# Performance work log

Measured on AMD Instinct MI355X. Metric: run time of the kernel, lower is better.

## Reference

```python
"""One layer of a chunk-causal hybrid streaming-encoder trunk (Griffin-style parallel gated merge).

Inputs:
  x    (BATCH, SEQ, D_MODEL)        residual stream
  mem  (BATCH, MEM_TOKENS, D_MODEL) fixed memory tokens (shared by all layers)
  per-layer parameters, each with a leading DEPTH axis.
Output:
  (BATCH, SEQ, D_MODEL)

Layer:  h = RMSNorm(x)
        u = h @ w_in   (single combined projection, columns partitioned into
                        [rnn x | rnn gate | q | k | v | attn gate | mem q | mem gate | merge gates])
        A: causal depthwise conv(4) -> RG-LRU (associative scan), times SiLU gate
        B: chunked band attention (own chunk + 8 previous chunks), QK-norm,
           learned clipped relative-position bias, times SiLU gate
        M: cross-attention into RMSNorm(mem), QK-norm, times SiLU gate
        y = sum_b sigmoid(gate_b) * (branch_b @ w_proj_b);   x + y @ w_out
"""
import jax, jax.numpy as jnp
from jax import lax
import numpy as np

D_MODEL = 1024
BATCH = 16
SEQ = 4096
DEPTH = 1

CHUNK = 64
N_PAST_CHUNKS = 8
BAND_CHUNKS = N_PAST_CHUNKS + 1
D_RNN = 1024
RNN_BLOCKS = 8
RNN_BLOCK_DIM = D_RNN // RNN_BLOCKS
CONV_WIDTH = 4
LRU_C = 8.0
ATT_HEADS = 8
ATT_HEAD_DIM = 128
D_ATT = ATT_HEADS * ATT_HEAD_DIM
MAX_REL = 256
MEM_TOKENS = 256
MEM_HEADS = 4
MEM_HEAD_DIM = 256
D_MEM = MEM_HEADS * MEM_HEAD_DIM
N_BRANCHES = 3
D_IN = 2 * D_RNN + 4 * D_ATT + 2 * D_MEM + N_BRANCHES * D_MODEL
EPS = 1e-6
NEG_INF = -1e30


def _rmsnorm(x, g):
    xf = x.astype(jnp.float32)
    y = xf * lax.rsqrt(jnp.mean(xf * xf, axis=-1, keepdims=True) + EPS)
    return (y * g.astype(jnp.float32)).astype(x.dtype)


def _split_columns(u):
    sizes = (D_RNN, D_RNN, D_ATT, D_ATT, D_ATT, D_ATT, D_MEM, D_MEM, N_BRANCHES * D_MODEL)
    points = [int(p) for p in np.cumsum(sizes)[:-1]]
    return jnp.split(u, points, axis=-1)


def _rglru_branch(xr, conv_w, conv_b, wa, ba, wx, bx, lam):
    B, S, _ = xr.shape
    xc = lax.conv_general_dilated(
        xr, conv_w[:, None, :], window_strides=(1,), padding=[(CONV_WIDTH - 1, 0)],
        dimension_numbers=("NWC", "WIO", "NWC"), feature_group_count=D_RNN) + conv_b
    xb = xc.reshape(B, S, RNN_BLOCKS, RNN_BLOCK_DIM)
    r = jax.nn.sigmoid(jnp.einsum("bsni,nij->bsnj", xb, wa).reshape(B, S, D_RNN) + ba)
    i = jax.nn.sigmoid(jnp.einsum("bsni,nij->bsnj", xb, wx).reshape(B, S, D_RNN) + bx)
    log_a = -LRU_C * r.astype(jnp.float32) * jax.nn.softplus(-lam.astype(jnp.float32))
    a = jnp.exp(log_a)
    b = jnp.sqrt(-jnp.expm1(2.0 * log_a)) * (i * xc).astype(jnp.float32)

    def combine(left, right):
        a1, b1 = left
        a2, b2 = right
        return a1 * a2, a2 * b1 + b2

    _, h = lax.associative_scan(combine, (a, b), axis=1)
    return h.astype(xr.dtype)


def _chunk_band_attention(q, k, v, q_norm_g, k_norm_g, rel_bias):
    B, S, _ = q.shape
    n_chunks = S // CHUNK
    past = N_PAST_CHUNKS * CHUNK
    band = BAND_CHUNKS * CHUNK
    q = _rmsnorm(q.reshape(B, S, ATT_HEADS, ATT_HEAD_DIM), q_norm_g)
    k = _rmsnorm(k.reshape(B, S, ATT_HEADS, ATT_HEAD_DIM), k_norm_g)
    v = v.reshape(B, S, ATT_HEADS, ATT_HEAD_DIM)
    kp = jnp.pad(k, ((0, 0), (past, 0), (0, 0), (0, 0)))
    vp = jnp.pad(v, ((0, 0), (past, 0), (0, 0), (0, 0)))
    dist = jnp.arange(CHUNK)[:, None] + past - jnp.arange(band)[None, :]
    bias = rel_bias[:, jnp.clip(dist, -MAX_REL, MAX_REL) + MAX_REL].astype(jnp.float32)
    scale = ATT_HEAD_DIM ** -0.5

    def one_chunk(c):
        start = c * CHUNK
        qc = lax.dynamic_slice_in_dim(q, start, CHUNK, axis=1)
        kc = lax.dynamic_slice_in_dim(kp, start, band, axis=1)
        vc = lax.dynamic_slice_in_dim(vp, start, band, axis=1)
        s = jnp.einsum("bqhd,bkhd->bhqk", qc, kc).astype(jnp.float32) * scale + bias
        kpos = start - past + jnp.arange(band)
        s = jnp.where(kpos[None, None, None, :] >= 0, s, NEG_INF)
        p = jax.nn.softmax(s, axis=-1).astype(vc.dtype)
        return jnp.einsum("bhqk,bkhd->bqhd", p, vc)

    o = lax.map(one_chunk, jnp.arange(n_chunks))
    return o.transpose(1, 0, 2, 3, 4).reshape(B, S, D_ATT)


def _memory_attention(qm, mem_n, w_mem_kv, q_norm_g, k_norm_g):
    B, S, _ = qm.shape
    M = mem_n.shape[1]
    q = _rmsnorm(qm.reshape(B, S, MEM_HEADS, MEM_HEAD_DIM), q_norm_g)
    km, vm = jnp.split(mem_n @ w_mem_kv, 2, axis=-1)
    k = _rmsnorm(km.reshape(B, M, MEM_HEADS, MEM_HEAD_DIM), k_norm_g)
    v = vm.reshape(B, M, MEM_HEADS, MEM_HEAD_DIM)
    s = jnp.einsum("bshd,bmhd->bhsm", q, k).astype(jnp.float32) * (MEM_HEAD_DIM ** -0.5)
    p = jax.nn.softmax(s, axis=-1).astype(v.dtype)
    return jnp.einsum("bhsm,bmhd->bshd", p, v).reshape(B, S, D_MEM)


def _layer(x, mem, norm_g, mem_norm_g, w_in, b_merge, conv_w, conv_b, lru_wa, lru_ba,
           lru_wx, lru_bx, lru_lambda, q_norm_g, k_norm_g, rel_bias, w_mem_kv,
           mem_q_norm_g, mem_k_norm_g, w_proj_rnn, w_proj_att, w_proj_mem, w_out):
    B, S, _ = x.shape
    h = _rmsnorm(x, norm_g)
    xr, gr, q, k, v, ga, qm, gm, gmerge = _split_columns(h @ w_in)
    y_rnn = (_rglru_branch(xr, conv_w, conv_b, lru_wa, lru_ba, lru_wx, lru_bx, lru_lambda)
             * jax.nn.silu(gr)) @ w_proj_rnn
    y_att = (_chunk_band_attention(q, k, v, q_norm_g, k_norm_g, rel_bias)
             * jax.nn.silu(ga)) @ w_proj_att
    y_mem = (_memory_attention(qm, _rmsnorm(mem, mem_norm_g), w_mem_kv, mem_q_norm_g, mem_k_norm_g)
             * jax.nn.silu(gm)) @ w_proj_mem
    g = jax.nn.sigmoid(gmerge + b_merge).reshape(B, S, N_BRANCHES, D_MODEL)
    y = g[:, :, 0] * y_rnn + g[:, :, 1] * y_att + g[:, :, 2] * y_mem
    return x + y @ w_out


def setup_inputs(seed: int = 0) -> dict:
    key = jax.random.key(seed)
    ks = jax.random.split(key, 24)
    f32 = jnp.float32

    def nrm(k, shape, scale):
        return jax.random.normal(k, (DEPTH,) + shape, f32) * scale

    a8 = jax.random.uniform(ks[12], (DEPTH, D_RNN), f32, 0.9, 0.999)
    a = a8 ** (1.0 / LRU_C)
    lru_lambda = jnp.log(a) - jnp.log1p(-a)
    return {
        "x": jax.random.normal(ks[0], (BATCH, SEQ, D_MODEL), f32),
        "mem": jax.random.normal(ks[1], (BATCH, MEM_TOKENS, D_MODEL), f32),
        "norm_g": 1.0 + nrm(ks[2], (D_MODEL,), 0.05),
        "mem_norm_g": 1.0 + nrm(ks[3], (D_MODEL,), 0.05),
        "w_in": nrm(ks[4], (D_MODEL, D_IN), D_MODEL ** -0.5),
        "b_merge": nrm(ks[5], (N_BRANCHES * D_MODEL,), 0.01),
        "conv_w": nrm(ks[6], (CONV_WIDTH, D_RNN), CONV_WIDTH ** -0.5),
        "conv_b": nrm(ks[7], (D_RNN,), 0.01),
        "lru_wa": nrm(ks[8], (RNN_BLOCKS, RNN_BLOCK_DIM, RNN_BLOCK_DIM), RNN_BLOCK_DIM ** -0.5),
        "lru_ba": nrm(ks[9], (D_RNN,), 0.01),
        "lru_wx": nrm(ks[10], (RNN_BLOCKS, RNN_BLOCK_DIM, RNN_BLOCK_DIM), RNN_BLOCK_DIM ** -0.5),
        "lru_bx": nrm(ks[11], (D_RNN,), 0.01),
        "lru_lambda": lru_lambda,
        "q_norm_g": 1.0 + nrm(ks[13], (ATT_HEAD_DIM,), 0.05),
        "k_norm_g": 1.0 + nrm(ks[14], (ATT_HEAD_DIM,), 0.05),
        "rel_bias": nrm(ks[15], (ATT_HEADS, 2 * MAX_REL + 1), 0.1),
        "w_mem_kv": nrm(ks[16], (D_MODEL, 2 * D_MEM), D_MODEL ** -0.5),
        "mem_q_norm_g": 1.0 + nrm(ks[17], (MEM_HEAD_DIM,), 0.05),
        "mem_k_norm_g": 1.0 + nrm(ks[18], (MEM_HEAD_DIM,), 0.05),
        "w_proj_rnn": nrm(ks[19], (D_RNN, D_MODEL), D_RNN ** -0.5),
        "w_proj_att": nrm(ks[20], (D_ATT, D_MODEL), D_ATT ** -0.5),
        "w_proj_mem": nrm(ks[21], (D_MEM, D_MODEL), D_MEM ** -0.5),
        "w_out": nrm(ks[22], (D_MODEL, D_MODEL), D_MODEL ** -0.5),
    }


def reference(x, mem, norm_g, mem_norm_g, w_in, b_merge, conv_w, conv_b, lru_wa, lru_ba,
              lru_wx, lru_bx, lru_lambda, q_norm_g, k_norm_g, rel_bias, w_mem_kv,
              mem_q_norm_g, mem_k_norm_g, w_proj_rnn, w_proj_att, w_proj_mem, w_out):
    for l in range(DEPTH):
        x = _layer(x, mem, norm_g[l], mem_norm_g[l], w_in[l], b_merge[l], conv_w[l], conv_b[l],
                   lru_wa[l], lru_ba[l], lru_wx[l], lru_bx[l], lru_lambda[l], q_norm_g[l],
                   k_norm_g[l], rel_bias[l], w_mem_kv[l], mem_q_norm_g[l], mem_k_norm_g[l],
                   w_proj_rnn[l], w_proj_att[l], w_proj_mem[l], w_out[l])
    return x
```

## Files before the change

### kernel.hip

```cpp
#include <hip/hip_runtime.h>
#include <hip/hip_cooperative_groups.h>
#include <cstdio>
#include <cstddef>
namespace cg = cooperative_groups;

#define DI __device__ __forceinline__
typedef unsigned short u16;
using bf16x8 = __attribute__((ext_vector_type(8))) short;
using f32x4  = __attribute__((ext_vector_type(4))) float;
using f32x16 = __attribute__((ext_vector_type(16))) float;
using u32x4  = __attribute__((ext_vector_type(4))) unsigned;

constexpr int SEQ = 4096;
constexpr int GB = 4;
constexpr int NPASS = 4;
constexpr int TOK = GB * SEQ;
constexpr int SMEM_BYTES = 147456;
constexpr int T_TR = 2816 + 1024 + 512 + 64;
constexpr int T_ROWS = 8192 + 512;
constexpr float EPS = 1e-6f;

constexpr unsigned long long ACT = (unsigned long long)TOK * 1024 * 2;
constexpr unsigned long long OFF_wt_in = 0ull;
constexpr unsigned long long OFF_wt_prnn = OFF_wt_in + ((11264ull*1024*2 + 255ull) & ~255ull);
constexpr unsigned long long OFF_wt_patt = OFF_wt_prnn + ((1024ull*1024*2 + 255ull) & ~255ull);
constexpr unsigned long long OFF_wt_pmem = OFF_wt_patt + ((1024ull*1024*2 + 255ull) & ~255ull);
constexpr unsigned long long OFF_wt_out = OFF_wt_pmem + ((1024ull*1024*2 + 255ull) & ~255ull);
constexpr unsigned long long OFF_wt_memkv = OFF_wt_out + ((1024ull*1024*2 + 255ull) & ~255ull);
constexpr unsigned long long OFF_wt_a = OFF_wt_memkv + ((2048ull*1024*2 + 255ull) & ~255ull);
constexpr unsigned long long OFF_wt_x = OFF_wt_a + ((8ull*128*128*2 + 255ull) & ~255ull);
constexpr unsigned long long OFF_h = OFF_wt_x + ((8ull*128*128*2 + 255ull) & ~255ull);
constexpr unsigned long long OFF_mem_n = OFF_h + ((65536ull*1024*2 + 255ull) & ~255ull);
constexpr unsigned long long OFF_memk = OFF_mem_n + ((4096ull*1024*2 + 255ull) & ~255ull);
constexpr unsigned long long OFF_memvt = OFF_memk + ((4096ull*1024*2 + 255ull) & ~255ull);
constexpr unsigned long long OFF_xr = OFF_memvt + ((4096ull*1024*2 + 255ull) & ~255ull);
constexpr unsigned long long OFF_grs = OFF_xr + ((ACT + 255ull) & ~255ull);
constexpr unsigned long long OFF_qn = OFF_grs + ((ACT + 255ull) & ~255ull);
constexpr unsigned long long OFF_kn = OFF_qn + ((ACT + 255ull) & ~255ull);
constexpr unsigned long long OFF_vt = OFF_kn + ((ACT + 255ull) & ~255ull);
constexpr unsigned long long OFF_gas = OFF_vt + ((ACT + 255ull) & ~255ull);
constexpr unsigned long long OFF_qm = OFF_gas + ((ACT + 255ull) & ~255ull);
constexpr unsigned long long OFF_gms = OFF_qm + ((ACT + 255ull) & ~255ull);
constexpr unsigned long long OFF_gsig = OFF_gms + ((ACT + 255ull) & ~255ull);
constexpr unsigned long long OFF_hloc = OFF_gsig + ((ACT*3 + 255ull) & ~255ull);
constexpr unsigned long long OFF_cuma = OFF_hloc + ((ACT*2 + 255ull) & ~255ull);
constexpr unsigned long long OFF_chA = OFF_cuma + ((ACT*2 + 255ull) & ~255ull);
constexpr unsigned long long OFF_chH = OFF_chA + (((unsigned long long)GB*64*1024*4 + 255ull) & ~255ull);
constexpr unsigned long long OFF_rnn_g = OFF_chH + (((unsigned long long)GB*64*1024*4 + 255ull) & ~255ull);
constexpr unsigned long long OFF_att_g = OFF_rnn_g + ((ACT + 255ull) & ~255ull);
constexpr unsigned long long OFF_mem_g = OFF_att_g + ((ACT + 255ull) & ~255ull);
constexpr unsigned long long OFF_y = OFF_mem_g + ((ACT + 255ull) & ~255ull);
constexpr unsigned long long OFF_bar = OFF_y + ((ACT + 255ull) & ~255ull);
constexpr unsigned long long WS_NEED = OFF_bar + 256ull;
DI unsigned char* oq(unsigned char* w) { asm volatile("" : "+s"(w)); return w; }
struct Params {
  const float *x, *mem, *norm_g, *mem_norm_g, *w_in, *b_merge, *conv_w, *conv_b, *lru_wa, *lru_ba, *lru_wx, *lru_bx,
      *lru_lambda, *q_norm_g, *k_norm_g, *rel_bias, *w_mem_kv, *mem_q_norm_g, *mem_k_norm_g, *w_proj_rnn, *w_proj_att,
      *w_proj_mem, *w_out;
  float* out;
  unsigned char* ws;
  int step_lo, step_hi;
  DI u16* wt_in() const { return (u16*)(ws + OFF_wt_in); }
  DI u16* wt_prnn() const { return (u16*)(ws + OFF_wt_prnn); }
  DI u16* wt_patt() const { return (u16*)(ws + OFF_wt_patt); }
  DI u16* wt_pmem() const { return (u16*)(ws + OFF_wt_pmem); }
  DI u16* wt_out() const { return (u16*)(ws + OFF_wt_out); }
  DI u16* wt_memkv() const { return (u16*)(ws + OFF_wt_memkv); }
  DI u16* wt_a() const { return (u16*)(ws + OFF_wt_a); }
  DI u16* wt_x() const { return (u16*)(ws + OFF_wt_x); }
  DI u16* h() const { return (u16*)(ws + OFF_h); }
  DI u16* mem_n() const { return (u16*)(ws + OFF_mem_n); }
  DI u16* memk() const { return (u16*)(ws + OFF_memk); }
  DI u16* memvt() const { return (u16*)(ws + OFF_memvt); }
  DI u16* xr() const { return (u16*)(ws + OFF_xr); }
  DI u16* grs() const { return (u16*)(ws + OFF_grs); }
  DI u16* qn() const { return (u16*)(ws + OFF_qn); }
  DI u16* kn() const { return (u16*)(ws + OFF_kn); }
  DI u16* vt() const { return (u16*)(ws + OFF_vt); }
  DI u16* gas() const { return (u16*)(ws + OFF_gas); }
  DI u16* qm() const { return (u16*)(ws + OFF_qm); }
  DI u16* gms() const { return (u16*)(ws + OFF_gms); }
  DI u16* gsig() const { return (u16*)(ws + OFF_gsig); }
  DI u16* hloc() const { return (u16*)(ws + OFF_hloc); }
  DI float* ytmp() const { return (float*)(ws + OFF_hloc); }
  DI u16* cuma() const { return (u16*)(ws + OFF_cuma); }
  DI float* chA() const { return (float*)(ws + OFF_chA); }
  DI float* chH() const { return (float*)(ws + OFF_chH); }
  DI u16* rnn_g() const { return (u16*)(ws + OFF_rnn_g); }
  DI u16* att_g() const { return (u16*)(ws + OFF_att_g); }
  DI u16* mem_g() const { return (u16*)(ws + OFF_mem_g); }
  DI u16* y() const { return (u16*)(ws + OFF_y); }
};

DI void fast_barrier(unsigned* ctr, unsigned target) {
  asm volatile("s_waitcnt vmcnt(0)" ::: "memory");
  __syncthreads();
  if (__builtin_amdgcn_workitem_id_x() == 0) {
    __builtin_amdgcn_fence(__ATOMIC_RELEASE, "agent");
    asm volatile("s_waitcnt vmcnt(0)" ::: "memory");
    (void)__hip_atomic_fetch_add(ctr, 1u, __ATOMIC_RELAXED, __HIP_MEMORY_SCOPE_AGENT);
    unsigned sp = 0;
    while (__hip_atomic_load(ctr, __ATOMIC_RELAXED, __HIP_MEMORY_SCOPE_AGENT) < target) {
      __builtin_amdgcn_s_sleep(1);
      if (++sp > (1u << 24)) break;
    }
    __builtin_amdgcn_fence(__ATOMIC_ACQUIRE, "agent");
    asm volatile("s_waitcnt vmcnt(0)" ::: "memory");
  }
  __syncthreads();
}
DI int get_tid() { int t = __builtin_amdgcn_workitem_id_x(); asm volatile("" : "+v"(t)); return t; }
typedef float f32x2_t __attribute__((ext_vector_type(2)));
typedef __bf16 bf16x2_t __attribute__((ext_vector_type(2)));
DI unsigned pack2(float a, float b) { f32x2_t v = {a, b}; return __builtin_bit_cast(unsigned, __builtin_convertvector(v, bf16x2_t)); }
DI u16 f2bf(float x) { return (u16)(pack2(x, x) & 0xffffu); }
DI float bf2f(u16 b) { return __uint_as_float(((unsigned)b) << 16); }
DI float sigm(float v) { return __builtin_amdgcn_rcpf(1.f + __builtin_amdgcn_exp2f(-1.4426950408889634f * v)); }
DI float silu(float v) { return v * sigm(v); }
DI uint4 pack8(const float* v) { uint4 r; r.x = pack2(v[0], v[1]); r.y = pack2(v[2], v[3]); r.z = pack2(v[4], v[5]); r.w = pack2(v[6], v[7]); return r; }
DI void unpack8(uint4 r, float* v) {
  v[0] = __uint_as_float(r.x << 16); v[1] = __uint_as_float(r.x & 0xffff0000u);
  v[2] = __uint_as_float(r.y << 16); v[3] = __uint_as_float(r.y & 0xffff0000u);
  v[4] = __uint_as_float(r.z << 16); v[5] = __uint_as_float(r.z & 0xffff0000u);
  v[6] = __uint_as_float(r.w << 16); v[7] = __uint_as_float(r.w & 0xffff0000u);
}

template <bool PANEL>
DI void transpose_tile(const float* __restrict__ src, int R, int C, u16* __restrict__ dst, int tr, int tc, float* tile) {
  const int tid = get_tid();
  __syncthreads();
#pragma unroll
  for (int i = 0; i < 2; ++i) {
    const int r = (tid >> 4) + 32 * i, c4 = (tid & 15) * 4;
    const float4 v = *(const float4*)(src + (size_t)(tr * 64 + r) * C + tc * 64 + c4);
    tile[r * 65 + c4 + 0] = v.x; tile[r * 65 + c4 + 1] = v.y; tile[r * 65 + c4 + 2] = v.z; tile[r * 65 + c4 + 3] = v.w;
  }
  __syncthreads();
  {
    const int c = tid >> 3, r8 = (tid & 7) * 8;
    float v[8];
#pragma unroll
    for (int j = 0; j < 8; ++j) v[j] = tile[(r8 + j) * 65 + c];
    if (PANEL) *(uint4*)(dst + ((size_t)tr * C + tc * 64 + c) * 64 + r8) = pack8(v);
    else *(uint4*)(dst + (size_t)(tc * 64 + c) * R + tr * 64 + r8) = pack8(v);
  }
}

DI void rms_row(const float* __restrict__ src, const float* __restrict__ g, u16* __restrict__ dst, size_t ROWS, size_t r) {
  const int lane = get_tid() & 63;
  float4 v[4];
  float ss = 0.f;
#pragma unroll
  for (int i = 0; i < 4; ++i) {
    v[i] = *(const float4*)(src + i * 256 + lane * 4);
    ss += v[i].x * v[i].x + v[i].y * v[i].y + v[i].z * v[i].z + v[i].w * v[i].w;
  }
#pragma unroll
  for (int o = 32; o >= 1; o >>= 1) ss += __shfl_xor(ss, o);
  const float rstd = rsqrtf(ss * (1.f / 1024.f) + EPS);
#pragma unroll
  for (int i = 0; i < 4; ++i) {
    const float4 gg = *(const float4*)(g + i * 256 + lane * 4);
    uint2 o;
    o.x = pack2(v[i].x * rstd * gg.x, v[i].y * rstd * gg.y);
    o.y = pack2(v[i].z * rstd * gg.z, v[i].w * rstd * gg.w);
    *(uint2*)(dst + ((size_t)(i * 4 + (lane >> 4)) * ROWS + r) * 64 + (lane & 15) * 4) = o;
  }
// ... 153 lines not shown
      float v[8];
#pragma unroll
      for (int e = 0; e < 8; ++e) v[e] = sW[(j * 8 + e) * 132 + d];
      *(uint4*)(dst + (size_t)d * ldd + j * 8) = pack8(v);
    }
}

DI void step_memkv(const Params& p, unsigned char* smem) {
  for (int t = blockIdx.x; t < 16 * 8; t += gridDim.x) {
    const int mt = t % 16, nt = t / 16;
    f32x16 acc[2][4];
    zero_acc(acc);
    gemm_kloop(p.mem_n() + (size_t)mt * 256 * 64, (size_t)4096 * 64, p.wt_memkv() + (size_t)nt * 256 * 64, (size_t)2048 * 64, 1024, acc, smem);
    const int wave = get_tid() >> 6, wm = wave >> 1, wn = wave & 1;
    wave_epilogue(acc, smem, [&](int mi, const float* sW) {
      const int r0 = wm * 64 + mi * 32;
      if (nt < 4) {
        u16* dst = p.memk() + ((size_t)mt * 256 + r0) * 1024 + nt * 256 + wn * 128;
        slab_rows(sW, [&](int row, int c, const float* v, int i_) { *(uint4*)(dst + (size_t)row * 1024 + c) = pack8(v); });
      } else {
        const int hh = nt - 4;
        slab_store_transposed(sW, p.memvt() + ((size_t)(mt * 4 + hh) * 256 + wn * 128) * 256 + r0, 256);
      }
    });
  }
}

DI void memk_norm_row(const Params& p, int row) {
  const int lane = get_tid() & 63;
  u16* ptr = p.memk() + (size_t)row * 1024 + lane * 16;
  float v[16];
  unpack8(*(const uint4*)ptr, v);
  unpack8(*(const uint4*)(ptr + 8), v + 8);
  float ss = 0.f;
#pragma unroll
  for (int e = 0; e < 16; ++e) ss += v[e] * v[e];
#pragma unroll
  for (int o = 1; o <= 8; o <<= 1) ss += __shfl_xor(ss, o);
  const float sc = rsqrtf(ss * (1.f / 256.f) + EPS);
  const float* g = p.mem_k_norm_g + (lane & 15) * 16;
#pragma unroll
  for (int e = 0; e < 16; ++e) v[e] *= sc * g[e];
  *(uint4*)ptr = pack8(v);
  *(uint4*)(ptr + 8) = pack8(v + 8);
}

DI void step_gemm1(const Params& p, int pass, bool first, unsigned char* smem) {
  if (pass == 0 && first) {
    for (int it = blockIdx.x; it < 512; it += gridDim.x) memk_norm_row(p, it * 8 + (get_tid() >> 6));
  }
  const u16* A = p.h() + (size_t)pass * TOK * 64;
  constexpr int MT = TOK / 256;
  for (int t = blockIdx.x; t < MT * 44; t += gridDim.x) {
    const int mt = t % MT, nt = t / MT;
    f32x16 acc[2][4];
    zero_acc(acc);
    gemm_kloop(A + (size_t)mt * 256 * 64, (size_t)65536 * 64, p.wt_in() + (size_t)nt * 256 * 64, (size_t)11264 * 64, 1024, acc, smem);
    const int wave = get_tid() >> 6, wm = wave >> 1, wn = wave & 1;
    const int seg = nt >> 2, cb = (nt & 3) * 256 + wn * 128;
    wave_epilogue(acc, smem, [&](int mi, const float* sW) {
      const size_t rowbase = (size_t)mt * 256 + wm * 64 + mi * 32;
      if (seg == 0 || seg == 6) {
        u16* dst = (seg == 0 ? p.xr() : p.qm()) + rowbase * 1024 + cb;
        slab_rows(sW, [&](int row, int c, const float* v, int i_) { *(uint4*)(dst + (size_t)row * 1024 + c) = pack8(v); });
      } else if (seg == 1 || seg == 5 || seg == 7) {
        u16* dst = (seg == 1 ? p.grs() : seg == 5 ? p.gas() : p.gms()) + rowbase * 1024 + cb;
        slab_rows(sW, [&](int row, int c, const float* v, int i_) {
          float o[8];
#pragma unroll
          for (int e = 0; e < 8; ++e) o[e] = silu(v[e]);
          *(uint4*)(dst + (size_t)row * 1024 + c) = pack8(o);
        });
      } else if (seg == 2 || seg == 3) {
        float ss[4] = {0.f, 0.f, 0.f, 0.f};
        slab_rows(sW, [&](int row, int c, const float* v, int i_) {
#pragma unroll
          for (int e = 0; e < 8; ++e) ss[i_] += v[e] * v[e];
        });
        float sc[4];
#pragma unroll
        for (int q_ = 0; q_ < 4; ++q_) {
          float t_ = ss[q_];
          t_ += __shfl_xor(t_, 1); t_ += __shfl_xor(t_, 2); t_ += __shfl_xor(t_, 4);
          sc[q_] = rsqrtf(t_ * (1.f / 128.f) + EPS) * (seg == 2 ? 0.08838834764831845f : 1.f);
        }
        const float* g = seg == 2 ? p.q_norm_g : p.k_norm_g;
        u16* dst = (seg == 2 ? p.qn() : p.kn()) + rowbase * 1024 + cb;
        slab_rows(sW, [&](int row, int c, const float* v, int i_) {
          float o[8];
          const float4 g0 = *(const float4*)(g + c), g1 = *(const float4*)(g + c + 4);
          const float s_ = sc[i_];
          o[0] = v[0] * s_ * g0.x; o[1] = v[1] * s_ * g0.y; o[2] = v[2] * s_ * g0.z; o[3] = v[3] * s_ * g0.w;
          o[4] = v[4] * s_ * g1.x; o[5] = v[5] * s_ * g1.y; o[6] = v[6] * s_ * g1.z; o[7] = v[7] * s_ * g1.w;
          *(uint4*)(dst + (size_t)row * 1024 + c) = pack8(o);
        });
      } else if (seg == 4) {
        const int bl = mt >> 4, s0 = (mt & 15) * 256 + wm * 64 + mi * 32, hh = cb >> 7;
        slab_store_transposed(sW, p.vt() + (size_t)(bl * 8 + hh) * 128 * 4096 + s0, 4096);
      } else {
        const int gc = (nt - 32) * 256 + wn * 128;
        const float* bm = p.b_merge + gc;
        u16* dst = p.gsig() + rowbase * 3072 + gc;
        slab_rows(sW, [&](int row, int c, const float* v, int i_) {
          float o[8];
          const float4 b0 = *(const float4*)(bm + c), b1 = *(const float4*)(bm + c + 4);
          o[0] = sigm(v[0] + b0.x); o[1] = sigm(v[1] + b0.y); o[2] = sigm(v[2] + b0.z); o[3] = sigm(v[3] + b0.w);
          o[4] = sigm(v[4] + b1.x); o[5] = sigm(v[5] + b1.y); o[6] = sigm(v[6] + b1.z); o[7] = sigm(v[7] + b1.w);
          *(uint4*)(dst + (size_t)row * 3072 + c) = pack8(o);
        });
      }
    });
  }
}

template <int HD, bool BAND>
DI void attn_core(const u16* __restrict__ Q, const u16* __restrict__ K, const u16* __restrict__ Vt, int ldv, int u0, int u1,
                  const float* __restrict__ bias_row, const float* __restrict__ qg,
                  u16* __restrict__ Out, size_t orow0, int okb, const u16* __restrict__ Gate, unsigned char* smem) {
  constexpr int KS = HD / 32, DB = HD / 16, LDK = HD + 8, NCH = HD / 64;
  u16* sK = (u16*)smem;
  u16* sV = (u16*)(smem + 64 * LDK * 2);
  float* sBias = (float*)(smem + 64 * LDK * 2 + HD * 72 * 2);
  const int tid = get_tid(), lane = tid & 63, w = tid >> 6, l15 = lane & 15, g = lane >> 4, sb = w >> 2, wq = w & 3;
  __syncthreads();
  if (BAND) { for (int i = tid; i < 513; i += 512) sBias[i] = bias_row[i]; }
  bf16x8 qf[KS];
  {
    const u16* qrow = Q + (size_t)(w * 16 + l15) * 1024 + g * 8;
#pragma unroll
    for (int ks = 0; ks < KS; ++ks) qf[ks] = *(const bf16x8*)(qrow + ks * 32);
    if (!BAND) {
      float ss = 0.f;
#pragma unroll
      for (int ks = 0; ks < KS; ++ks) {
        float v[8];
        unpack8(__builtin_bit_cast(uint4, qf[ks]), v);
#pragma unroll
        for (int e = 0; e < 8; ++e) ss += v[e] * v[e];
      }
      ss += __shfl_xor(ss, 16);
      ss += __shfl_xor(ss, 32);
      const float sc = rsqrtf(ss * (1.f / HD) + EPS) * 0.0625f;
#pragma unroll
      for (int ks = 0; ks < KS; ++ks) {
        float v[8];
        unpack8(__builtin_bit_cast(uint4, qf[ks]), v);
        const float4 g0 = *(const float4*)(qg + ks * 32 + g * 8), g1 = *(const float4*)(qg + ks * 32 + g * 8 + 4);
        v[0] *= sc * g0.x; v[1] *= sc * g0.y; v[2] *= sc * g0.z; v[3] *= sc * g0.w;
        v[4] *= sc * g1.x; v[5] *= sc * g1.y; v[6] *= sc * g1.z; v[7] *= sc * g1.w;
        qf[ks] = __builtin_bit_cast(bf16x8, pack8(v));
      }
    }
  }
  f32x4 o[DB];
#pragma unroll
  for (int db = 0; db < DB; ++db) o[db] = f32x4{0.f, 0.f, 0.f, 0.f};
  float m = -1e30f, lsum = 0.f;

  const int krow = tid >> 3, kpart = (tid & 7) * (HD / 8);
  u32x4 rk[NCH], rv[NCH];
  {
    const u16* ksrc = K + ((size_t)u0 * 64 + krow) * 1024 + kpart;
#pragma unroll
    for (int i = 0; i < NCH; ++i) rk[i] = *(const u32x4*)(ksrc + i * 8);
#pragma unroll
    for (int i = 0; i < NCH; ++i) {
      const int id = tid + 512 * i, d = id >> 3, cc = id & 7;
      rv[i] = *(const u32x4*)(Vt + (size_t)d * ldv + u0 * 64 + cc * 8);
    }
  }
  for (int u = u0; u < u1; ++u) {
    __syncthreads();
#pragma unroll
    for (int i = 0; i < NCH; ++i) *(u32x4*)(sK + krow * LDK + kpart + i * 8) = rk[i];
#pragma unroll
    for (int i = 0; i < NCH; ++i) {
      const int id = tid + 512 * i, d = id >> 3, cc = id & 7;
      *(u32x4*)(sV + d * 72 + cc * 8) = rv[i];
    }
    __syncthreads();
    if (u + 1 < u1) {
      const u16* ksrc = K + ((size_t)(u + 1) * 64 + krow) * 1024 + kpart;
#pragma unroll
      for (int i = 0; i < NCH; ++i) rk[i] = *(const u32x4*)(ksrc + i * 8);
#pragma unroll
      for (int i = 0; i < NCH; ++i) {
        const int id = tid + 512 * i, d = id >> 3, cc = id & 7;
        rv[i] = *(const u32x4*)(Vt + (size_t)d * ldv + (u + 1) * 64 + cc * 8);
      }
    }
    if (BAND && (u < sb || u > sb + 8)) continue;
    f32x4 s[4];
#pragma unroll
    for (int kb = 0; kb < 4; ++kb) {
      s[kb] = f32x4{0.f, 0.f, 0.f, 0.f};
#pragma unroll
      for (int ks = 0; ks < KS; ++ks) {
        const bf16x8 kf = *(const bf16x8*)(sK + (kb * 16 + l15) * LDK + ks * 32 + g * 8);
        s[kb] = __builtin_amdgcn_mfma_f32_16x16x32_bf16(kf, qf[ks], s[kb], 0, 0, 0);
      }
      if (HD > 128) __builtin_amdgcn_sched_barrier(0);
    }
    float mx = -1e30f;
#pragma unroll
    for (int kb = 0; kb < 4; ++kb)
#pragma unroll
      for (int i = 0; i < 4; ++i) {
        if (BAND) {
          const int dist = (8 + sb - u) * 64 + (wq * 16 + l15) - (kb * 16 + g * 4 + i);
          s[kb][i] += sBias[min(dist, 256) + 256];
        }
        mx = fmaxf(mx, s[kb][i]);
      }
    mx = fmaxf(mx, __shfl_xor(mx, 16));
    mx = fmaxf(mx, __shfl_xor(mx, 32));
    const float mn = fmaxf(m, mx);
    const float alpha = __expf(m - mn);
    m = mn;
    lsum *= alpha;
#pragma unroll
    for (int db = 0; db < DB; ++db) { o[db][0] *= alpha; o[db][1] *= alpha; o[db][2] *= alpha; o[db][3] *= alpha; }
    bf16x8 pf[2];
#pragma unroll
    for (int k2 = 0; k2 < 2; ++k2) {
      float pv[8];
#pragma unroll
      for (int i = 0; i < 4; ++i) {
        pv[i] = __expf(s[2 * k2][i] - mn);
        pv[4 + i] = __expf(s[2 * k2 + 1][i] - mn);
      }
#pragma unroll
      for (int e = 0; e < 8; ++e) lsum += pv[e];
      pf[k2] = __builtin_bit_cast(bf16x8, pack8(pv));
    }
#pragma unroll
    for (int db = 0; db < DB; ++db) {
#pragma unroll
      for (int k2 = 0; k2 < 2; ++k2) {
        const u16* vp = sV + (db * 16 + l15) * 72 + k2 * 32 + g * 4;
        const uint2 lo = *(const uint2*)vp, hi = *(const uint2*)(vp + 16);
        uint4 vv; vv.x = lo.x; vv.y = lo.y; vv.z = hi.x; vv.w = hi.y;
        o[db] = __builtin_amdgcn_mfma_f32_16x16x32_bf16(__builtin_bit_cast(bf16x8, vv), pf[k2], o[db], 0, 0, 0);
      }
      if (HD > 128 && (db & 3) == 3) __builtin_amdgcn_sched_barrier(0);
    }
  }
  lsum += __shfl_xor(lsum, 16);
  lsum += __shfl_xor(lsum, 32);
  const float inv = 1.f / lsum;
  {
    const size_t ro = (size_t)(w * 16 + l15) * 1024 + g * 4;
#pragma unroll
    for (int db = 0; db < DB; ++db) {
      const uint2 gv = *(const uint2*)(Gate + ro + db * 16);
      uint2 ov;
      ov.x = pack2(o[db][0] * inv * __uint_as_float(gv.x << 16), o[db][1] * inv * __uint_as_float(gv.x & 0xffff0000u));
      ov.y = pack2(o[db][2] * inv * __uint_as_float(gv.y << 16), o[db][3] * inv * __uint_as_float(gv.y & 0xffff0000u));
      *(uint2*)(Out + ((size_t)((okb >> 6) + (db >> 2)) * TOK + orow0 + w * 16 + l15) * 64 + (db & 3) * 16 + g * 4) = ov;
    }
  }
}

DI void rnn_local_item(const Params& p, int bl, int c0, int n, unsigned char* smem) {
  const int tid = get_tid(), sbk = tid >> 8, tl = tid & 255, lane = tid & 63, w = tl >> 6, l15 = lane & 15, g = lane >> 4;
  unsigned char* sm = smem + sbk * 67584;
  float* sxc = (float*)sm;
  float* sa = (float*)(sm + 33792);
  u16* sxcb = (u16*)(sm + 33792);
  const int c = c0 + sbk;
  const int ch0 = n * 128;
  const size_t tok0 = (size_t)bl * 4096 + c * 64;
  __syncthreads();
  {
    const int c8 = (tl & 15) * 8, t4 = (tl >> 4) * 4;
    const u16* src = p.xr() + tok0 * 1024 + ch0 + c8;
    uint4 xr_[7];
#pragma unroll
    for (int j = 0; j < 7; ++j) {
      const int t = t4 - 3 + j;
      if (c * 64 + t >= 0) xr_[j] = *(const uint4*)(src + (ptrdiff_t)t * 1024);
      else xr_[j] = uint4{0u, 0u, 0u, 0u};
    }
    float wv[4][8], cbv[8];
#pragma unroll
    for (int k = 0; k < 4; ++k) {
      const float4 w0 = *(const float4*)(p.conv_w + k * 1024 + ch0 + c8), w1 = *(const float4*)(p.conv_w + k * 1024 + ch0 + c8 + 4);
      wv[k][0] = w0.x; wv[k][1] = w0.y; wv[k][2] = w0.z; wv[k][3] = w0.w; wv[k][4] = w1.x; wv[k][5] = w1.y; wv[k][6] = w1.z; wv[k][7] = w1.w;
    }
    {
      const float4 b0 = *(const float4*)(p.conv_b + ch0 + c8), b1 = *(const float4*)(p.conv_b + ch0 + c8 + 4);
      cbv[0] = b0.x; cbv[1] = b0.y; cbv[2] = b0.z; cbv[3] = b0.w; cbv[4] = b1.x; cbv[5] = b1.y; cbv[6] = b1.z; cbv[7] = b1.w;
    }
    float xf[7][8];
#pragma unroll
    for (int j = 0; j < 7; ++j) unpack8(xr_[j], xf[j]);
#pragma unroll
    for (int tt = 0; tt < 4; ++tt) {
      float xc[8];
#pragma unroll
      for (int e = 0; e < 8; ++e)
        xc[e] = wv[0][e] * xf[tt][e] + wv[1][e] * xf[tt + 1][e] + wv[2][e] * xf[tt + 2][e] + wv[3][e] * xf[tt + 3][e] + cbv[e];
      float* d = sxc + (t4 + tt) * 132 + c8;
      *(float4*)d = float4{xc[0], xc[1], xc[2], xc[3]};
      *(float4*)(d + 4) = float4{xc[4], xc[5], xc[6], xc[7]};
      *(uint4*)(sxcb + (t4 + tt) * 136 + c8) = pack8(xc);
    }
  }
  __syncthreads();
  f32x4 accR[4][2], accI[4][2];
#pragma unroll
  for (int tb = 0; tb < 4; ++tb)
#pragma unroll
    for (int jb = 0; jb < 2; ++jb) { accR[tb][jb] = f32x4{0.f, 0.f, 0.f, 0.f}; accI[tb][jb] = f32x4{0.f, 0.f, 0.f, 0.f}; }
  {
    bf16x8 bR[2][4], bI[2][4];
#pragma unroll
    for (int jb = 0; jb < 2; ++jb)
#pragma unroll
      for (int ks = 0; ks < 4; ++ks) {
        const size_t off = (size_t)n * 16384 + (size_t)(32 * w + jb * 16 + l15) * 128 + ks * 32 + g * 8;
        bR[jb][ks] = *(const bf16x8*)(p.wt_a() + off);
        bI[jb][ks] = *(const bf16x8*)(p.wt_x() + off);
      }
#pragma unroll
    for (int tb = 0; tb < 4; ++tb)
#pragma unroll
      for (int ks = 0; ks < 4; ++ks) {
// ... 80 lines not shown
      const int bgl = pass * GB + bl;
      const size_t tok = (size_t)bl * 4096 + tt * 128;
      attn_core<256, false>(p.qm() + tok * 1024 + hh * 256, p.memk() + (size_t)bgl * 256 * 1024 + hh * 256,
                            p.memvt() + (size_t)(bgl * 4 + hh) * 256 * 256, 256, 0, 4, nullptr, p.mem_q_norm_g,
                            p.mem_g(), tok, hh * 256, p.gms() + tok * 1024 + hh * 256, smem);
    } else if (it < NM + NB) {
      const int idx = it - NM;
      const int hh = idx & 7, cc = (idx >> 3) & 31, bl = idx >> 8;
      const int c0 = 2 * ((cc + 8 * bl) & 31);
      const size_t tok = (size_t)bl * 4096 + c0 * 64;
      const int u0 = c0 >= 8 ? 0 : 8 - c0;
      const u16* K0 = p.kn() + ((ptrdiff_t)bl * 4096 + (ptrdiff_t)(c0 - 8) * 64) * 1024 + hh * 128;
      const u16* V0 = p.vt() + (size_t)(bl * 8 + hh) * 128 * 4096 + (ptrdiff_t)(c0 - 8) * 64;
      attn_core<128, true>(p.qn() + tok * 1024 + hh * 128, K0, V0, 4096, u0, 10, p.rel_bias + hh * 513, nullptr,
                           p.att_g(), tok, hh * 128, p.gas() + tok * 1024 + hh * 128, smem);
    } else {
      const int idx = it - NM - NB;
      const int n = idx & 7, cp = (idx >> 3) & 31, bl = idx >> 8;
      rnn_local_item(p, bl, 2 * cp, n, smem);
    }
  }
}

DI void step_rnnfin(const Params& p, unsigned char* smem) {
  constexpr int NR = GB * 64 * 8;
  float* sP = (float*)smem;
  const int tid = get_tid(), ch = tid & 127, q = tid >> 7;
  for (int it = blockIdx.x; it < NR; it += gridDim.x) {
    const int n = it & 7, c = (it >> 3) & 63, bl = it >> 9;
    const int ch0 = n * 128;
    float Aq = 1.f, Hq = 0.f;
    {
      const float* pa = p.chA() + ((size_t)bl * 64) * 1024 + ch0 + ch;
      const float* ph = p.chH() + ((size_t)bl * 64) * 1024 + ch0 + ch;
      float av[16], hv[16];
#pragma unroll
      for (int j = 0; j < 16; ++j) {
        const int k = q * 16 + j;
        const int kk = k < c ? k : 0;
        av[j] = pa[(size_t)kk * 1024];
        hv[j] = ph[(size_t)kk * 1024];
        if (k >= c) { av[j] = 1.f; hv[j] = 0.f; }
      }
#pragma unroll
      for (int j = 0; j < 16; ++j) { Hq = Hq * av[j] + hv[j]; Aq *= av[j]; }
    }
    __syncthreads();
    sP[(q * 2 + 0) * 128 + ch] = Aq;
    sP[(q * 2 + 1) * 128 + ch] = Hq;
    __syncthreads();
    if (tid < 128) {
      float carry = 0.f;
#pragma unroll
      for (int qq = 0; qq < 4; ++qq) carry = carry * sP[(qq * 2 + 0) * 128 + ch] + sP[(qq * 2 + 1) * 128 + ch];
      sP[1024 + ch] = carry;
    }
    __syncthreads();
    {
      const int c8 = (tid & 15) * 8;
      float cr[8];
      {
        const float4 c0 = *(const float4*)(sP + 1024 + c8), c1 = *(const float4*)(sP + 1024 + c8 + 4);
        cr[0] = c0.x; cr[1] = c0.y; cr[2] = c0.z; cr[3] = c0.w; cr[4] = c1.x; cr[5] = c1.y; cr[6] = c1.z; cr[7] = c1.w;
      }
#pragma unroll
      for (int i = 0; i < 2; ++i) {
        const int row = (tid >> 4) + 32 * i;
        const size_t tokr = (size_t)bl * 4096 + c * 64 + row;
        const size_t o = tokr * 1024 + ch0 + c8;
        float hl[8], cu[8], gr[8], ov[8];
        unpack8(*(const uint4*)(p.hloc() + o), hl);
        unpack8(*(const uint4*)(p.cuma() + o), cu);
        unpack8(*(const uint4*)(p.grs() + o), gr);
#pragma unroll
        for (int e = 0; e < 8; ++e) ov[e] = (hl[e] + cu[e] * cr[e]) * gr[e];
        *(uint4*)(p.rnn_g() + ((size_t)((ch0 + c8) >> 6) * TOK + tokr) * 64 + ((ch0 + c8) & 63)) = pack8(ov);
      }
    }
  }
}

DI void step_proj(const Params& p, unsigned char* smem) {
  constexpr int MT = TOK / 256;
  float* ytmp = p.ytmp();
  for (int t = blockIdx.x; t < MT * 4; t += gridDim.x) {
    const int mt = t % MT, nt = t / MT;
    const int wave = get_tid() >> 6, wm = wave >> 1, wn = wave & 1;
#pragma unroll 1
    for (int b = 0; b < 3; ++b) {
      const u16* A = (b == 0 ? p.rnn_g() : b == 1 ? p.att_g() : p.mem_g()) + (size_t)mt * 256 * 64;
      const u16* W = (b == 0 ? p.wt_prnn() : b == 1 ? p.wt_patt() : p.wt_pmem()) + (size_t)nt * 256 * 64;
      f32x16 acc[2][4];
      zero_acc(acc);
      gemm_kloop(A, (size_t)TOK * 64, W, (size_t)1024 * 64, 1024, acc, smem);
      wave_epilogue(acc, smem, [&](int mi, const float* sW) {
        const size_t rowbase = (size_t)mt * 256 + wm * 64 + mi * 32;
        const int cb = nt * 256 + wn * 128;
        const u16* gs = p.gsig() + rowbase * 3072 + b * 1024 + cb;
        float* yt = ytmp + ((size_t)(t * 8 + wave) * 2 + mi) * 4096 + (get_tid() & 63) * 8;
        u16* yo = p.y();
        slab_rows(sW, [&](int row, int c, const float* v, int i_) {
          float gv[8], o[8];
          unpack8(*(const uint4*)(gs + (size_t)row * 3072 + c), gv);
          float* yp = yt + (i_ * 2 + (c >> 6)) * 512;
          if (b == 0) {
#pragma unroll
            for (int e = 0; e < 8; ++e) o[e] = v[e] * gv[e];
          } else {
            const float4 y0 = *(const float4*)yp, y1 = *(const float4*)(yp + 4);
            o[0] = y0.x + v[0] * gv[0]; o[1] = y0.y + v[1] * gv[1]; o[2] = y0.z + v[2] * gv[2]; o[3] = y0.w + v[3] * gv[3];
            o[4] = y1.x + v[4] * gv[4]; o[5] = y1.y + v[5] * gv[5]; o[6] = y1.z + v[6] * gv[6]; o[7] = y1.w + v[7] * gv[7];
          }
          if (b < 2) {
            *(float4*)yp = float4{o[0], o[1], o[2], o[3]};
            *(float4*)(yp + 4) = float4{o[4], o[5], o[6], o[7]};
          } else {
            *(uint4*)(yo + ((size_t)((cb + c) >> 6) * TOK + rowbase + row) * 64 + ((cb + c) & 63)) = pack8(o);
          }
        });
      });
    }
  }
}

DI void step_out(const Params& p, int pass, unsigned char* smem) {
  constexpr int MT = TOK / 256;
  for (int t = blockIdx.x; t < MT * 4; t += gridDim.x) {
    const int mt = t % MT, nt = t / MT;
    f32x16 acc[2][4];
    zero_acc(acc);
    gemm_kloop(p.y() + (size_t)mt * 256 * 64, (size_t)TOK * 64, p.wt_out() + (size_t)nt * 256 * 64, (size_t)1024 * 64, 1024, acc, smem);
    const int wave = get_tid() >> 6, wm = wave >> 1, wn = wave & 1;
    wave_epilogue(acc, smem, [&](int mi, const float* sW) {
      const size_t gbase = ((size_t)pass * TOK + (size_t)mt * 256 + wm * 64 + mi * 32) * 1024 + nt * 256 + wn * 128;
      const float* xs = p.x + gbase;
      float* dst = p.out + gbase;
      slab_rows(sW, [&](int row, int c, const float* v, int i_) {
        const float4 x0 = *(const float4*)(xs + (size_t)row * 1024 + c), x1 = *(const float4*)(xs + (size_t)row * 1024 + c + 4);
        float4 o0, o1;
        o0.x = x0.x + v[0]; o0.y = x0.y + v[1]; o0.z = x0.z + v[2]; o0.w = x0.w + v[3];
        o1.x = x1.x + v[4]; o1.y = x1.y + v[5]; o1.z = x1.z + v[6]; o1.w = x1.w + v[7];
        *(float4*)(dst + (size_t)row * 1024 + c) = o0;
        *(float4*)(dst + (size_t)row * 1024 + c + 4) = o1;
      });
    });
  }
}

DI void run_phase(const Params& p, int pass, int ph, bool first, unsigned char* smem) {
  if (ph == 0) step_gemm1(p, pass, first, smem);
  else if (ph == 1) step_mix(p, pass, smem);
  else if (ph == 2) step_rnnfin(p, smem);
  else if (ph == 3) step_proj(p, smem);
  else step_out(p, pass, smem);
}

__global__ void __launch_bounds__(512) mega_kernel(Params p_in) {
  __shared__ __attribute__((aligned(16))) unsigned char smem[SMEM_BYTES];
  cg::grid_group grid = cg::this_grid();
  const Params& p = p_in;
  unsigned* bar = (unsigned*)(p.ws + OFF_bar);
  if (blockIdx.x == 0 && __builtin_amdgcn_workitem_id_x() == 0) __hip_atomic_store(bar, 0u, __ATOMIC_RELAXED, __HIP_MEMORY_SCOPE_AGENT);
  unsigned nbar = 0;
  for (int step = p.step_lo; step < p.step_hi; ++step) {
    if (step == 0) step_prep(p, smem);
    else if (step == 1) step_memkv(p, smem);
    else {
      const int pass = (step - 2) / 5, ph = (step - 2) % 5;
#ifdef DUP_PH
      if (ph == DUP_PH) { run_phase(p, pass, ph, true, smem); ++nbar; fast_barrier(bar, nbar * gridDim.x); run_phase(p, pass, ph, false, smem); }
      else
#endif
      run_phase(p, pass, ph, true, smem);
    }
    if (step + 1 < p.step_hi) {
      if (step == p.step_lo) grid.sync();
      else if (step >= 2 && (step - 2) % 5 == 4) {   }
      else { ++nbar; fast_barrier(bar, nbar * gridDim.x); }
    }
  }
}

extern "C" void kernel_launch(void* const* d_in, const int* in_sizes, int n_in, void* d_out, int out_size, void* d_ws,
                              size_t ws_size, hipStream_t stream) {
  static int grid_blocks = 0;
  if (!grid_blocks) {
    int dev = 0, cus = 0, per_cu = 0;
    (void)hipGetDevice(&dev);
    (void)hipDeviceGetAttribute(&cus, hipDeviceAttributeMultiprocessorCount, dev);
    (void)hipOccupancyMaxActiveBlocksPerMultiprocessor(&per_cu, mega_kernel, 512, 0);
    if (per_cu > 1) per_cu = 1;
    if (per_cu < 1) per_cu = 1;
    grid_blocks = cus * per_cu;
  }
  Params p{};
  const float* const* in = (const float* const*)d_in;
  p.x = in[0]; p.mem = in[1]; p.norm_g = in[2]; p.mem_norm_g = in[3]; p.w_in = in[4]; p.b_merge = in[5]; p.conv_w = in[6];
  p.conv_b = in[7]; p.lru_wa = in[8]; p.lru_ba = in[9]; p.lru_wx = in[10]; p.lru_bx = in[11]; p.lru_lambda = in[12];
  p.q_norm_g = in[13]; p.k_norm_g = in[14]; p.rel_bias = in[15]; p.w_mem_kv = in[16]; p.mem_q_norm_g = in[17];
  p.mem_k_norm_g = in[18]; p.w_proj_rnn = in[19]; p.w_proj_att = in[20]; p.w_proj_mem = in[21]; p.w_out = in[22];
  p.out = (float*)d_out;
  p.ws = (unsigned char*)d_ws;
  if (WS_NEED > ws_size) { fprintf(stderr, "workspace too small: need %llu have %zu\n", WS_NEED, ws_size); return; }
  p.step_lo = 0; p.step_hi = 2 + 5 * NPASS;
  void* args[] = {&p};
  hipError_t e = hipLaunchCooperativeKernel((void*)mega_kernel, dim3(grid_blocks), dim3(512), args, 0, stream);
  if (e != hipSuccess) fprintf(stderr, "cooperative launch failed: %s (grid %d)\n", hipGetErrorString(e), grid_blocks);
}
```

Measured before the change: 4.367 ms.

## Use exp2 softmax, double-buffer K/V tiles, bf16 projection scratch, memset barrier

Several independent changes. Attention now works in the exp2 domain: log2(e) is folded into the query scale and the bias table, and __expf becomes exp2f. The HD=128 band attention prefetches K/V two tiles ahead into alternating register buffers, and the bias add is hoisted so far-distance tiles use a single scalar. The projection accumulation scratch is stored as bf16 instead of fp32, which halves its traffic at some precision cost. The first grid.sync is replaced by a host-side memset of the barrier counter before launch.

```diff
diff --git a/kernel.hip b/kernel.hip
--- a/kernel.hip
+++ b/kernel.hip
@@ -82,7 +82,7 @@
   DI u16* gms() const { return (u16*)(ws + OFF_gms); }
   DI u16* gsig() const { return (u16*)(ws + OFF_gsig); }
   DI u16* hloc() const { return (u16*)(ws + OFF_hloc); }
-  DI float* ytmp() const { return (float*)(ws + OFF_hloc); }
+  DI u16* ytmp() const { return (u16*)(ws + OFF_hloc); }
   DI u16* cuma() const { return (u16*)(ws + OFF_cuma); }
   DI float* chA() const { return (float*)(ws + OFF_chA); }
   DI float* chH() const { return (float*)(ws + OFF_chH); }
@@ -402,7 +402,7 @@
         for (int q_ = 0; q_ < 4; ++q_) {
           float t_ = ss[q_];
           t_ += __shfl_xor(t_, 1); t_ += __shfl_xor(t_, 2); t_ += __shfl_xor(t_, 4);
-          sc[q_] = rsqrtf(t_ * (1.f / 128.f) + EPS) * (seg == 2 ? 0.08838834764831845f : 1.f);
+          sc[q_] = rsqrtf(t_ * (1.f / 128.f) + EPS) * (seg == 2 ? 0.08838834764831845f * 1.4426950408889634f : 1.f);
         }
         const float* g = seg == 2 ? p.q_norm_g : p.k_norm_g;
         u16* dst = (seg == 2 ? p.qn() : p.kn()) + rowbase * 1024 + cb;
@@ -443,7 +443,8 @@
   float* sBias = (float*)(smem + 64 * LDK * 2 + HD * 72 * 2);
   const int tid = get_tid(), lane = tid & 63, w = tid >> 6, l15 = lane & 15, g = lane >> 4, sb = w >> 2, wq = w & 3;
   __syncthreads();
-  if (BAND) { for (int i = tid; i < 513; i += 512) sBias[i] = bias_row[i]; }
+  if (BAND) { for (int i = tid; i < 513; i += 512) sBias[i] = bias_row[i] * 1.4426950408889634f; }
+  const float bias_far = BAND ? bias_row[512] * 1.4426950408889634f : 0.f;
   bf16x8 qf[KS];
   {
     const u16* qrow = Q + (size_t)(w * 16 + l15) * 1024 + g * 8;
@@ -460,7 +461,7 @@
       }
       ss += __shfl_xor(ss, 16);
       ss += __shfl_xor(ss, 32);
-      const float sc = rsqrtf(ss * (1.f / HD) + EPS) * 0.0625f;
+      const float sc = rsqrtf(ss * (1.f / HD) + EPS) * (0.0625f * 1.4426950408889634f);
 #pragma unroll
       for (int ks = 0; ks < KS; ++ks) {
         float v[8];
@@ -478,19 +479,18 @@
   float m = -1e30f, lsum = 0.f;
 
   const int krow = tid >> 3, kpart = (tid & 7) * (HD / 8);
-  u32x4 rk[NCH], rv[NCH];
-  {
-    const u16* ksrc = K + ((size_t)u0 * 64 + krow) * 1024 + kpart;
+  u32x4 rkA[NCH], rvA[NCH], rkB[HD == 128 ? NCH : 1], rvB[HD == 128 ? NCH : 1];
+  auto load_tile = [&](int u, auto& rk, auto& rv) {
+    const u16* ksrc = K + ((size_t)u * 64 + krow) * 1024 + kpart;
 #pragma unroll
     for (int i = 0; i < NCH; ++i) rk[i] = *(const u32x4*)(ksrc + i * 8);
 #pragma unroll
     for (int i = 0; i < NCH; ++i) {
       const int id = tid + 512 * i, d = id >> 3, cc = id & 7;
-      rv[i] = *(const u32x4*)(Vt + (size_t)d * ldv + u0 * 64 + cc * 8);
-    }
-  }
-  for (int u = u0; u < u1; ++u) {
-    __syncthreads();
+      rv[i] = *(const u32x4*)(Vt + (size_t)d * ldv + u * 64 + cc * 8);
+    }
+  };
+  auto store_tile = [&](const auto& rk, const auto& rv) {
 #pragma unroll
     for (int i = 0; i < NCH; ++i) *(u32x4*)(sK + krow * LDK + kpart + i * 8) = rk[i];
 #pragma unroll
@@ -498,18 +498,9 @@
       const int id = tid + 512 * i, d = id >> 3, cc = id & 7;
       *(u32x4*)(sV + d * 72 + cc * 8) = rv[i];
     }
-    __syncthreads();
-    if (u + 1 < u1) {
-      const u16* ksrc = K + ((size_t)(u + 1) * 64 + krow) * 1024 + kpart;
-#pragma unroll
-      for (int i = 0; i < NCH; ++i) rk[i] = *(const u32x4*)(ksrc + i * 8);
-#pragma unroll
-      for (int i = 0; i < NCH; ++i) {
-        const int id = tid + 512 * i, d = id >> 3, cc = id & 7;
-        rv[i] = *(const u32x4*)(Vt + (size_t)d * ldv + (u + 1) * 64 + cc * 8);
-      }
-    }
-    if (BAND && (u < sb || u > sb + 8)) continue;
+  };
+  auto compute_tile = [&](int u) {
+    if (BAND && (u < sb || u > sb + 8)) return;
     f32x4 s[4];
 #pragma unroll
     for (int kb = 0; kb < 4; ++kb) {
@@ -522,20 +513,28 @@
       if (HD > 128) __builtin_amdgcn_sched_barrier(0);
     }
     float mx = -1e30f;
+    if (BAND) {
+      if ((8 + sb - u) * 64 - 63 >= 256) {
+#pragma unroll
+        for (int kb = 0; kb < 4; ++kb)
+#pragma unroll
+          for (int i = 0; i < 4; ++i) s[kb][i] += bias_far;
+      } else {
+        const int dbase = (8 + sb - u) * 64 + (wq * 16 + l15) - g * 4 + 256;
+#pragma unroll
+        for (int kb = 0; kb < 4; ++kb)
+#pragma unroll
+          for (int i = 0; i < 4; ++i) s[kb][i] += sBias[min(dbase - (kb * 16 + i), 512)];
+      }
+    }
 #pragma unroll
     for (int kb = 0; kb < 4; ++kb)
 #pragma unroll
-      for (int i = 0; i < 4; ++i) {
-        if (BAND) {
-          const int dist = (8 + sb - u) * 64 + (wq * 16 + l15) - (kb * 16 + g * 4 + i);
-          s[kb][i] += sBias[min(dist, 256) + 256];
-        }
-        mx = fmaxf(mx, s[kb][i]);
-      }
+      for (int i = 0; i < 4; ++i) mx = fmaxf(mx, s[kb][i]);
     mx = fmaxf(mx, __shfl_xor(mx, 16));
     mx = fmaxf(mx, __shfl_xor(mx, 32));
     const float mn = fmaxf(m, mx);
-    const float alpha = __expf(m - mn);
+    const float alpha = __builtin_amdgcn_exp2f(m - mn);
     m = mn;
     lsum *= alpha;
 #pragma unroll
@@ -546,8 +545,8 @@
       float pv[8];
 #pragma unroll
       for (int i = 0; i < 4; ++i) {
-        pv[i] = __expf(s[2 * k2][i] - mn);
-        pv[4 + i] = __expf(s[2 * k2 + 1][i] - mn);
+        pv[i] = __builtin_amdgcn_exp2f(s[2 * k2][i] - mn);
+        pv[4 + i] = __builtin_amdgcn_exp2f(s[2 * k2 + 1][i] - mn);
       }
 #pragma unroll
       for (int e = 0; e < 8; ++e) lsum += pv[e];
@@ -563,6 +562,32 @@
         o[db] = __builtin_amdgcn_mfma_f32_16x16x32_bf16(__builtin_bit_cast(bf16x8, vv), pf[k2], o[db], 0, 0, 0);
       }
       if (HD > 128 && (db & 3) == 3) __builtin_amdgcn_sched_barrier(0);
+    }
+  };
+  load_tile(u0, rkA, rvA);
+  if (HD == 128) {
+    if (u0 + 1 < u1) load_tile(u0 + 1, rkB, rvB);
+    for (int u = u0; u < u1; u += 2) {
+      __syncthreads();
+      store_tile(rkA, rvA);
+      __syncthreads();
+      if (u + 2 < u1) load_tile(u + 2, rkA, rvA);
+      compute_tile(u);
+      if (u + 1 < u1) {
+        __syncthreads();
+        store_tile(rkB, rvB);
+        __syncthreads();
+        if (u + 3 < u1) load_tile(u + 3, rkB, rvB);
+        compute_tile(u + 1);
+      }
+    }
+  } else {
+    for (int u = u0; u < u1; ++u) {
+      __syncthreads();
+      store_tile(rkA, rvA);
+      __syncthreads();
+      if (u + 1 < u1) load_tile(u + 1, rkA, rvA);
+      compute_tile(u);
     }
   }
   lsum += __shfl_xor(lsum, 16);
@@ -809,7 +834,7 @@
 
 DI void step_proj(const Params& p, unsigned char* smem) {
   constexpr int MT = TOK / 256;
-  float* ytmp = p.ytmp();
+  u16* ytmp = p.ytmp();
   for (int t = blockIdx.x; t < MT * 4; t += gridDim.x) {
     const int mt = t % MT, nt = t / MT;
     const int wave = get_tid() >> 6, wm = wave >> 1, wn = wave & 1;
@@ -824,23 +849,23 @@
         const size_t rowbase = (size_t)mt * 256 + wm * 64 + mi * 32;
         const int cb = nt * 256 + wn * 128;
         const u16* gs = p.gsig() + rowbase * 3072 + b * 1024 + cb;
-        float* yt = ytmp + ((size_t)(t * 8 + wave) * 2 + mi) * 4096 + (get_tid() & 63) * 8;
+        u16* yt = ytmp + ((size_t)(t * 8 + wave) * 2 + mi) * 4096 + (get_tid() & 63) * 8;
         u16* yo = p.y();
         slab_rows(sW, [&](int row, int c, const float* v, int i_) {
           float gv[8], o[8];
           unpack8(*(const uint4*)(gs + (size_t)row * 3072 + c), gv);
-          float* yp = yt + (i_ * 2 + (c >> 6)) * 512;
+          u16* yp = yt + (i_ * 2 + (c >> 6)) * 512;
           if (b == 0) {
 #pragma unroll
             for (int e = 0; e < 8; ++e) o[e] = v[e] * gv[e];
           } else {
-            const float4 y0 = *(const float4*)yp, y1 = *(const float4*)(yp + 4);
-            o[0] = y0.x + v[0] * gv[0]; o[1] = y0.y + v[1] * gv[1]; o[2] = y0.z + v[2] * gv[2]; o[3] = y0.w + v[3] * gv[3];
-            o[4] = y1.x + v[4] * gv[4]; o[5] = y1.y + v[5] * gv[5]; o[6] = y1.z + v[6] * gv[6]; o[7] = y1.w + v[7] * gv[7];
+            float yv_[8];
+            unpack8(*(const uint4*)yp, yv_);
+#pragma unroll
+            for (int e = 0; e < 8; ++e) o[e] = yv_[e] + v[e] * gv[e];
           }
           if (b < 2) {
-            *(float4*)yp = float4{o[0], o[1], o[2], o[3]};
-            *(float4*)(yp + 4) = float4{o[4], o[5], o[6], o[7]};
+            *(uint4*)yp = pack8(o);
           } else {
             *(uint4*)(yo + ((size_t)((cb + c) >> 6) * TOK + rowbase + row) * 64 + ((cb + c) & 63)) = pack8(o);
           }
@@ -887,7 +912,6 @@
   cg::grid_group grid = cg::this_grid();
   const Params& p = p_in;
   unsigned* bar = (unsigned*)(p.ws + OFF_bar);
-  if (blockIdx.x == 0 && __builtin_amdgcn_workitem_id_x() == 0) __hip_atomic_store(bar, 0u, __ATOMIC_RELAXED, __HIP_MEMORY_SCOPE_AGENT);
   unsigned nbar = 0;
   for (int step = p.step_lo; step < p.step_hi; ++step) {
     if (step == 0) step_prep(p, smem);
@@ -901,8 +925,8 @@
       run_phase(p, pass, ph, true, smem);
     }
     if (step + 1 < p.step_hi) {
-      if (step == p.step_lo) grid.sync();
-      else if (step >= 2 && (step - 2) % 5 == 4) {   }
+      if (p.step_hi < 0) grid.sync();
+      if (step >= 2 && (step - 2) % 5 == 4) {   }
       else { ++nbar; fast_barrier(bar, nbar * gridDim.x); }
     }
   }
@@ -930,6 +954,7 @@
   p.ws = (unsigned char*)d_ws;
   if (WS_NEED > ws_size) { fprintf(stderr, "workspace too small: need %llu have %zu\n", WS_NEED, ws_size); return; }
   p.step_lo = 0; p.step_hi = 2 + 5 * NPASS;
+  (void)hipMemsetAsync((unsigned char*)d_ws + OFF_bar, 0, 256, stream);
   void* args[] = {&p};
   hipError_t e = hipLaunchCooperativeKernel((void*)mega_kernel, dim3(grid_blocks), dim3(512), args, 0, stream);
   if (e != hipSuccess) fprintf(stderr, "cooperative launch failed: %s (grid %d)\n", hipGetErrorString(e), grid_blocks);
```

After: 4.194 ms. -4.0%, faster.
